# Kernel optimization log

Measured on AMD Instinct MI355X. Metric: run time of the kernel, lower is better.

Reference implementation:

```python
"""Hybrid bidirectional encoder layer with parallel head groups (Hymba-style).

Each layer:
  mixing sub-layer (sandwich RMSNorm): one combined input projection whose columns are
  partitioned into [q | k | v] for 2-D neighbourhood attention heads (NATTEN style,
  learned 2-D relative position bias) and [x | gate] for a bidirectional RG-LRU
  (Griffin recurrent block: centred width-4 depthwise conv, forward + backward RG-LRU
  scans with separate gate / decay parameters, summed, times GeLU gate). Each group's
  output is RMS-normalised, concatenated and sent through one output projection.
  channel sub-layer (sandwich RMSNorm): dense SwiGLU FFN.
  per-layer input embedding (Gemma-3n style): p[i] projected to D_MODEL, gated by a
  sigmoid of the (normalised) residual stream, RMS-normalised, added to the residual.

Inputs:  x (BATCH, SEQ, D_MODEL), p (DEPTH, BATCH, SEQ, 256), per-layer weights stacked
         on a leading DEPTH axis.
Output:  (BATCH, SEQ, D_MODEL).
"""
import jax, jax.numpy as jnp
from jax import lax

D_MODEL = 2048
BATCH = 4
SEQ = 8192
DEPTH = 1

GRID_W = 64
D_ATTN = D_MODEL // 2
HEAD_DIM = 128
N_ATTN_HEADS = D_ATTN // HEAD_DIM
WIN_R = 8
WIN_C = 16
D_REC = D_MODEL - D_ATTN
REC_BLOCKS = 8
REC_BLOCK_W = D_REC // REC_BLOCKS
CONV_W = 4
C_RG = 8.0
D_IN_PROJ = 3 * D_ATTN + 2 * D_REC
D_FF = -(-8 * D_MODEL // (3 * 256)) * 256
D_PLE = 256
EPS = 1e-6
NEG_INF = -1e9


def rms_norm(x, g):
    x32 = x.astype(jnp.float32)
    y = x32 * lax.rsqrt(jnp.mean(x32 * x32, axis=-1, keepdims=True) + EPS)
    return (y * g.astype(jnp.float32)).astype(x.dtype)


def neighborhood_attention(q, k, v, rpb):
    """q, k, v: (B, S, H, Dh); rpb: (H, 2*WIN_R-1, 2*WIN_C-1). Returns (B, S, H*Dh)."""
    B, S, H, Dh = q.shape
    rows = S // GRID_W
    kr = min(WIN_R, rows)
    cols = jnp.arange(GRID_W)
    cstart = jnp.clip(cols - WIN_C // 2, 0, GRID_W - WIN_C)
    col_ok = (cols[None, :] >= cstart[:, None]) & (cols[None, :] < cstart[:, None] + WIN_C)
    dc_idx = jnp.clip(cols[None, :] - cols[:, None] + WIN_C - 1, 0, 2 * WIN_C - 2)
    bias_col = jnp.where(col_ok[None, None], rpb.astype(jnp.float32)[:, :, dc_idx], NEG_INF)
    scale = HEAD_DIM ** -0.5
    qg = (q * scale).reshape(B, rows, GRID_W, H, Dh)
    kg = k.reshape(B, rows, GRID_W, H, Dh)
    vg = v.reshape(B, rows, GRID_W, H, Dh)

    def row_block(r):
        rstart = jnp.clip(r - kr // 2, 0, rows - kr)
        q_r = lax.dynamic_index_in_dim(qg, r, axis=1, keepdims=False)
        k_r = lax.dynamic_slice_in_dim(kg, rstart, kr, axis=1)
        v_r = lax.dynamic_slice_in_dim(vg, rstart, kr, axis=1)
        dr_idx = rstart + jnp.arange(kr) - r + WIN_R - 1
        bias = jnp.take(bias_col, dr_idx, axis=1)
        s = jnp.einsum('bqhd,bkwhd->bhkqw', q_r, k_r,
                       preferred_element_type=jnp.float32) + bias
        pr = jax.nn.softmax(s, axis=(2, 4)).astype(v.dtype)
        return jnp.einsum('bhkqw,bkwhd->bqhd', pr, v_r)

    out = lax.map(row_block, jnp.arange(rows))
    return out.transpose(1, 0, 2, 3, 4).reshape(B, S, H * Dh)


def linear_scan(a, b):
    """h_t = a_t * h_{t-1} + b_t along axis 1, h_{-1} = 0."""
    def combine(l, r):
        return (l[0] * r[0], r[0] * l[1] + r[1])
    return lax.associative_scan(combine, (a, b), axis=1)[1]


def rglru_bidirectional(xr, conv_w, conv_b, w_a, b_a, w_i, b_i, lam):
    """xr: (B, S, D_REC); conv_w (CONV_W, D_REC); gate weights (2, NB, BW, BW); lam (2, D_REC)."""
    B, S, _ = xr.shape
    left = CONV_W // 2
    xp = jnp.pad(xr, ((0, 0), (left, CONV_W - 1 - left), (0, 0)))
    xc = conv_b + xp[:, 0:S] * conv_w[0]
    for j in range(1, CONV_W):
        xc = xc + xp[:, j:j + S] * conv_w[j]
    xb = xc.reshape(B, S, REC_BLOCKS, REC_BLOCK_W)
    r_gate = jax.nn.sigmoid(
        jnp.einsum('bsnc,zncd->zbsnd', xb, w_a).reshape(2, B, S, D_REC) + b_a[:, None, None, :])
    i_gate = jax.nn.sigmoid(
        jnp.einsum('bsnc,zncd->zbsnd', xb, w_i).reshape(2, B, S, D_REC) + b_i[:, None, None, :])
    log_a = -C_RG * r_gate.astype(jnp.float32) * jax.nn.softplus(-lam.astype(jnp.float32))[:, None, None, :]
    a = jnp.exp(log_a)
    bterm = jnp.sqrt(-jnp.expm1(2.0 * log_a)) * i_gate.astype(jnp.float32) * xc.astype(jnp.float32)[None]
    h_fwd = linear_scan(a[0], bterm[0])
    h_bwd = jnp.flip(linear_scan(jnp.flip(a[1], axis=1), jnp.flip(bterm[1], axis=1)), axis=1)
    return (h_fwd + h_bwd).astype(xr.dtype)


def setup_inputs(seed: int = 0) -> dict:
    key = jax.random.key(seed)
    ks = jax.random.split(key, 32)
    f32 = jnp.float32

    def nrm(k, shape, scale):
        return jax.random.normal(k, shape, f32) * scale

    def gain(k, n):
        return 1.0 + 0.02 * jax.random.normal(k, (DEPTH, n), f32)

    u = jax.random.uniform(ks[10], (DEPTH, 2, D_REC), f32, minval=0.9, maxval=0.999)
    a0 = u ** (1.0 / C_RG)
    lam = jnp.log(a0) - jnp.log1p(-a0)
    return {
        "x": nrm(ks[0], (BATCH, SEQ, D_MODEL), 1.0),
        "p": nrm(ks[1], (DEPTH, BATCH, SEQ, D_PLE), 1.0),
        "g_mix_pre": gain(ks[2], D_MODEL),
        "w_in": nrm(ks[3], (DEPTH, D_MODEL, D_IN_PROJ), D_MODEL ** -0.5),
        "rpb": nrm(ks[4], (DEPTH, N_ATTN_HEADS, 2 * WIN_R - 1, 2 * WIN_C - 1), 0.02),
        "conv_w": nrm(ks[5], (DEPTH, CONV_W, D_REC), CONV_W ** -0.5),
        "conv_b": nrm(ks[6], (DEPTH, D_REC), 0.01),
        "w_rg_a": nrm(ks[7], (DEPTH, 2, REC_BLOCKS, REC_BLOCK_W, REC_BLOCK_W), REC_BLOCK_W ** -0.5),
        "b_rg_a": nrm(ks[8], (DEPTH, 2, D_REC), 0.01),
        "w_rg_i": nrm(ks[9], (DEPTH, 2, REC_BLOCKS, REC_BLOCK_W, REC_BLOCK_W), REC_BLOCK_W ** -0.5),
        "b_rg_i": nrm(ks[11], (DEPTH, 2, D_REC), 0.01),
        "lam": lam,
        "g_attn_out": gain(ks[12], D_ATTN),
        "g_rec_out": gain(ks[13], D_REC),
        "w_out": nrm(ks[14], (DEPTH, D_ATTN + D_REC, D_MODEL), (D_ATTN + D_REC) ** -0.5),
        "g_mix_post": gain(ks[15], D_MODEL),
        "g_ffn_pre": gain(ks[16], D_MODEL),
        "w_ffn_gate": nrm(ks[17], (DEPTH, D_MODEL, D_FF), D_MODEL ** -0.5),
        "w_ffn_up": nrm(ks[18], (DEPTH, D_MODEL, D_FF), D_MODEL ** -0.5),
        "w_ffn_down": nrm(ks[19], (DEPTH, D_FF, D_MODEL), D_FF ** -0.5),
        "g_ffn_post": gain(ks[20], D_MODEL),
        "g_ple_pre": gain(ks[21], D_MODEL),
        "w_ple_gate": nrm(ks[22], (DEPTH, D_MODEL, D_MODEL), D_MODEL ** -0.5),
        "w_ple_proj": nrm(ks[23], (DEPTH, D_PLE, D_MODEL), D_PLE ** -0.5),
        "g_ple_post": gain(ks[24], D_MODEL),
    }


def reference(x, p, g_mix_pre, w_in, rpb, conv_w, conv_b, w_rg_a, b_rg_a, w_rg_i, b_rg_i,
              lam, g_attn_out, g_rec_out, w_out, g_mix_post, g_ffn_pre, w_ffn_gate,
              w_ffn_up, w_ffn_down, g_ffn_post, g_ple_pre, w_ple_gate, w_ple_proj, g_ple_post):
    B, S, _ = x.shape
    h = x
    for i in range(DEPTH):
        hn = rms_norm(h, g_mix_pre[i])
        u = hn @ w_in[i]
        q, k, v, xr, yg = jnp.split(
            u, [D_ATTN, 2 * D_ATTN, 3 * D_ATTN, 3 * D_ATTN + D_REC], axis=-1)
        attn = neighborhood_attention(
            q.reshape(B, S, N_ATTN_HEADS, HEAD_DIM),
            k.reshape(B, S, N_ATTN_HEADS, HEAD_DIM),
            v.reshape(B, S, N_ATTN_HEADS, HEAD_DIM), rpb[i])
        rec = rglru_bidirectional(xr, conv_w[i], conv_b[i], w_rg_a[i], b_rg_a[i],
                                  w_rg_i[i], b_rg_i[i], lam[i]) * jax.nn.gelu(yg)
        mixed = jnp.concatenate(
            [rms_norm(attn, g_attn_out[i]), rms_norm(rec, g_rec_out[i])], axis=-1) @ w_out[i]
        h = h + rms_norm(mixed, g_mix_post[i])
        fn = rms_norm(h, g_ffn_pre[i])
        ff = (jax.nn.silu(fn @ w_ffn_gate[i]) * (fn @ w_ffn_up[i])) @ w_ffn_down[i]
        h = h + rms_norm(ff, g_ffn_post[i])
        gate = jax.nn.sigmoid(rms_norm(h, g_ple_pre[i]) @ w_ple_gate[i])
        ple = p[i] @ w_ple_proj[i]
        h = h + rms_norm(gate * ple, g_ple_post[i])
    return h
```

## Files before the change

### kernel.hip

```cpp
#include <hip/hip_runtime.h>
#include <hip/hip_cooperative_groups.h>
#include <cstdio>
namespace cg = cooperative_groups;

#ifndef MK_ONE_LAUNCH
#define MK_ONE_LAUNCH 1
#endif
#ifndef PH_MASK
#define PH_MASK 0xFFF
#endif
#define PH_ON(k) ((PH_MASK >> (k)) & 1)
#ifndef DUP_MASK
#define DUP_MASK 0x0
#endif
#define NREP(k) (1 + ((DUP_MASK >> (k)) & 1))
#ifndef NAIVE_ATTN
#define NAIVE_ATTN 0
#endif

#define LAS __attribute__((address_space(3)))
typedef unsigned short bf16_t;
typedef short bf16x8 __attribute__((ext_vector_type(8)));
typedef short s16x4 __attribute__((ext_vector_type(4)));
typedef float f32x4 __attribute__((ext_vector_type(4)));
// ... 146 lines not shown
    for (int i = 0; i < 2; ++i) { int R, C; stage_rc(tid * 16 + i * 8192, R, C); const int Rb = Epi::PERM ? ((R & ~31) + perm32(R & 31)) : R;
        voffA[i] = (unsigned)(R * K + C) * 2u; voffB[i] = (unsigned)(Rb * K + C) * 2u; }
    const size_t kstep = (size_t)(BK * 2);
    const size_t hstep = (size_t)HALF * K * 2;
    const size_t tstep = 2 * hstep;
    const unsigned ldsw = (unsigned)wid * 1024u;
    const int aoff = lds_byte(wr * 64 + fr, fq * 8), boff = lds_byte(wc * 32 + fr, fq * 8);
#define PG8_SA(b, h) (((b) * 2 + (h)) * HTB)
#define PG8_SB(b, h) ((4 + (b) * 2 + (h)) * HTB)
#define PG8_STAGE(bufoff, gbase, voff) do { _Pragma("unroll") for (int _i = 0; _i < 2; ++_i) \
        __builtin_amdgcn_global_load_lds((const unsigned*)((const char*)(gbase) + (voff)[_i]), (LAS unsigned*)(lds + (bufoff) + ldsw + _i * 8192), 16, 0, 0); } while (0)
#define PG8_LDA(dst, b, h) do { _Pragma("unroll") for (int m = 0; m < 4; ++m) _Pragma("unroll") for (int k = 0; k < 2; ++k) dst[m][k] = *(const LAS bf16x8*)(lds + PG8_SA(b, h) + aoff + m * 2048 + k * 1024); } while (0)
#define PG8_LDB(dst, b, h) do { _Pragma("unroll") for (int n = 0; n < 2; ++n) _Pragma("unroll") for (int k = 0; k < 2; ++k) dst[n][k] = *(const LAS bf16x8*)(lds + PG8_SB(b, h) + boff + n * 2048 + k * 1024); } while (0)
#define PG8_MMA(ai, bj, At, Bt) do { __builtin_amdgcn_s_setprio(1); _Pragma("unroll") for (int m = 0; m < 4; ++m) _Pragma("unroll") for (int n = 0; n < 2; ++n) _Pragma("unroll") for (int k = 0; k < 2; ++k) \
        acc[ai][bj][m][n] = __builtin_amdgcn_mfma_f32_16x16x32_bf16(Bt[n][k], At[m][k], acc[ai][bj][m][n], 0, 0, 0); __builtin_amdgcn_s_setprio(0); } while (0)
#define PG8_WAIT_V(n) asm volatile("s_waitcnt vmcnt(" #n ")" ::: "memory")
#define PG8_WAIT_L(n) asm volatile("s_waitcnt lgkmcnt(" #n ")" ::: "memory")
#define PG8_BAR __builtin_amdgcn_s_barrier()
#define PG8_SCHED __builtin_amdgcn_sched_barrier(0)
    Unit cur, nxt; int ui = 0;
    if (!S.next(0, cur)) return;
    f32x4 acc[2][2][4][2];
#pragma unroll
    for (int a = 0; a < 2; ++a)
#pragma unroll
        for (int b = 0; b < 2; ++b)
#pragma unroll
            for (int m = 0; m < 4; ++m)
#pragma unroll
                for (int n = 0; n < 2; ++n) acc[a][b][m][n] = (f32x4){0.f, 0.f, 0.f, 0.f};
    bf16x8 At[4][2], B0[2][2], B1[2][2];
    const char* cA = (const char*)g.A + (size_t)cur.pm * tstep; const char* cB = (const char*)g.Bt + (size_t)cur.pn * tstep;
    PG8_STAGE(PG8_SB(0, 0), cB, voffB); PG8_STAGE(PG8_SA(0, 0), cA, voffA); PG8_STAGE(PG8_SB(0, 1), cB + hstep, voffB); PG8_STAGE(PG8_SA(0, 1), cA + hstep, voffA);
    if (wr == 1) PG8_BAR;
    PG8_WAIT_V(4); PG8_BAR;
    PG8_STAGE(PG8_SB(1, 0), cB + kstep, voffB); PG8_STAGE(PG8_SA(1, 0), cA + kstep, voffA); PG8_STAGE(PG8_SB(1, 1), cB + hstep + kstep, voffB);
    PG8_WAIT_V(6); PG8_BAR;
    for (;;) {
        const bool has_next = S.next(ui + 1, nxt);
        const char* nA = has_next ? (const char*)g.A + (size_t)nxt.pm * tstep : cA; const char* nB = has_next ? (const char*)g.Bt + (size_t)nxt.pn * tstep : cB;
        for (int t = 0; t < nt; t += 2) {
            const bool last = (t == nt - 2);
            const char* a1 = cA + (size_t)(t + 1) * kstep;
            const char* a2 = last ? nA : cA + (size_t)(t + 2) * kstep; const char* b2 = last ? nB : cB + (size_t)(t + 2) * kstep;
            const char* a3 = a2 + kstep; const char* b3 = b2 + kstep;
            PG8_LDB(B0, 0, 0); PG8_SCHED; PG8_LDA(At, 0, 0); PG8_STAGE(PG8_SA(1, 1), a1 + hstep, voffA);
            PG8_WAIT_L(8); PG8_BAR; PG8_WAIT_L(0); PG8_MMA(0, 0, At, B0); PG8_BAR; PG8_SCHED;
            PG8_LDB(B1, 0, 1); PG8_STAGE(PG8_SB(0, 0), b2, voffB);
            PG8_BAR; PG8_WAIT_L(0); PG8_MMA(0, 1, At, B1); PG8_BAR;
            PG8_LDA(At, 0, 1); PG8_STAGE(PG8_SA(0, 0), a2, voffA);
            PG8_BAR; PG8_WAIT_L(0); PG8_MMA(1, 0, At, B0); PG8_BAR; PG8_SCHED;
            PG8_STAGE(PG8_SB(0, 1), b2 + hstep, voffB);
            PG8_WAIT_V(6); PG8_BAR; PG8_MMA(1, 1, At, B1); PG8_BAR;
            PG8_LDB(B0, 1, 0); PG8_SCHED; PG8_LDA(At, 1, 0); PG8_STAGE(PG8_SA(0, 1), a2 + hstep, voffA);
            PG8_WAIT_L(8); PG8_BAR; PG8_WAIT_L(0); PG8_MMA(0, 0, At, B0); PG8_BAR; PG8_SCHED;
            PG8_LDB(B1, 1, 1); PG8_STAGE(PG8_SB(1, 0), b3, voffB);
            PG8_BAR; PG8_WAIT_L(0); PG8_MMA(0, 1, At, B1); PG8_BAR;
            PG8_LDA(At, 1, 1); PG8_STAGE(PG8_SA(1, 0), a3, voffA);
            PG8_BAR; PG8_WAIT_L(0); PG8_MMA(1, 0, At, B0); PG8_BAR; PG8_SCHED;
            PG8_STAGE(PG8_SB(1, 1), b3 + hstep, voffB);
            PG8_WAIT_V(6); PG8_BAR; PG8_MMA(1, 1, At, B1); PG8_BAR;
        }
        E(acc, cur, wr, wc, fr, fq);
        if (!has_next) break;
#pragma unroll
        for (int a = 0; a < 2; ++a)
#pragma unroll
            for (int b = 0; b < 2; ++b)
#pragma unroll
                for (int m = 0; m < 4; ++m)
#pragma unroll
                    for (int n = 0; n < 2; ++n) acc[a][b][m][n] = (f32x4){0.f, 0.f, 0.f, 0.f};
        cur = nxt; cA = nA; cB = nB; ++ui;
    }
    PG8_WAIT_V(0);
    if (wr == 0) PG8_BAR;
    PG8_BAR;
#undef PG8_SA
#undef PG8_SB
#undef PG8_STAGE
#undef PG8_LDA
#undef PG8_LDB
#undef PG8_MMA
#undef PG8_WAIT_V
#undef PG8_WAIT_L
#undef PG8_BAR
#undef PG8_SCHED
}
}

__device__ __forceinline__ void p0_transpose_item(const float* W, int N, bf16_t* WT, int ldk, int k0, int n0, long dst_row0, LAS float* scr, int lane, const float* gk = nullptr) {
#pragma unroll 8
    for (int i = 0; i < 32; ++i) { const int kk = 2 * i + (lane >> 5); scr[kk * 33 + (lane & 31)] = W[(size_t)(k0 + kk) * N + n0 + (lane & 31)] * (gk ? gk[k0 + kk] : 1.0f); }
    asm volatile("s_waitcnt lgkmcnt(0)" ::: "memory");
    const int c = lane & 7;
#pragma unroll
    for (int j = 0; j < 4; ++j) { const int n = (lane >> 3) + 8 * j; const LAS float* s = scr + (8 * c) * 33 + n;
        u32x4 o; o.x = cvt_pk_bf16(s[0 * 33], s[1 * 33]); o.y = cvt_pk_bf16(s[2 * 33], s[3 * 33]); o.z = cvt_pk_bf16(s[4 * 33], s[5 * 33]); o.w = cvt_pk_bf16(s[6 * 33], s[7 * 33]);
        *(u32x4*)(WT + (size_t)(dst_row0 + n) * ldk + k0 + 8 * c) = o; }
    asm volatile("s_waitcnt lgkmcnt(0)" ::: "memory");
}

__device__ __forceinline__ void p0_phase(const Args& a, LAS unsigned char* lds, int tid, int wid, int lane) {
    unsigned char* ws = a.ws;
    LAS float* scr = (LAS float*)(lds + wid * 16384);
    const int gw = blockIdx.x * 8 + wid, NGW = gridDim.x * 8;
    constexpr int I_IN = 32 * 160, I_OUT = 32 * 64, I_G = 32 * 176, I_U = I_G, I_D = 88 * 64, I_PG = 32 * 64, I_PP = 4 * 64, I_RG = 32 * 8;
    constexpr int NITEMS = I_IN + I_OUT + I_G + I_U + I_D + I_PG + I_PP + I_RG;
    for (int it = gw; it < NITEMS; it += NGW) {
        int r = it;
        if (r < I_IN) { const int kb = r / 160, nb = r % 160; p0_transpose_item(a.in[3], DIN, (bf16_t*)(ws + WS_WIN), DM, kb * 64, nb * 32, nb * 32, scr, lane); continue; } r -= I_IN;
        if (r < I_OUT) { const int kb = r / 64, nb = r % 64; p0_transpose_item(a.in[14], DM, (bf16_t*)(ws + WS_WOUT), DM, kb * 64, nb * 32, nb * 32, scr, lane); continue; } r -= I_OUT;
        if (r < I_G) { const int kb = r / 176, nb = r % 176, n0 = nb * 32; p0_transpose_item(a.in[17], DFF, (bf16_t*)(ws + WS_WGU), DM, kb * 64, n0, (n0 >> 7) * 256 + (n0 & 127), scr, lane, a.in[16]); continue; } r -= I_G;
        if (r < I_U) { const int kb = r / 176, nb = r % 176, n0 = nb * 32; p0_transpose_item(a.in[18], DFF, (bf16_t*)(ws + WS_WGU), DM, kb * 64, n0, (n0 >> 7) * 256 + 128 + (n0 & 127), scr, lane, a.in[16]); continue; } r -= I_U;
        if (r < I_D) { const int kb = r / 64, nb = r % 64; p0_transpose_item(a.in[19], DM, (bf16_t*)(ws + WS_WD), DFF, kb * 64, nb * 32, nb * 32, scr, lane); continue; } r -= I_D;
        if (r < I_PG) { const int kb = r / 64, nb = r % 64; p0_transpose_item(a.in[22], DM, (bf16_t*)(ws + WS_WPG), DM, kb * 64, nb * 32, nb * 32, scr, lane, a.in[21]); continue; } r -= I_PG;
        if (r < I_PP) { const int kb = r / 64, nb = r % 64; p0_transpose_item(a.in[23], DM, (bf16_t*)(ws + WS_WPP), DPLE, kb * 64, nb * 32, nb * 32, scr, lane); continue; } r -= I_PP;
        { const int mat = r >> 3, sub = r & 7, kb = sub >> 2, nb = sub & 3; const int zn = mat & 15, z = zn >> 3, n = zn & 7, ty = (mat >> 4) * 2 + z;
          const float* src = (mat < 16 ? a.in[7] : a.in[9]) + (size_t)zn * 16384;
          p0_transpose_item(src, 128, (bf16_t*)(ws + WS_WG), 128, kb * 64, nb * 32, n * 512 + ty * 128 + nb * 32, scr, lane); }
    }
    const float* x = a.in[0]; const float* g = a.in[2]; bf16_t* XN = (bf16_t*)(ws + WS_XN);
    for (int m = gw; m < MTOK; m += NGW) {
        const f32x4* xr = (const f32x4*)(x + (size_t)m * DM);
        f32x4 v[8]; float s = 0.f;
#pragma unroll
        for (int j = 0; j < 8; ++j) { v[j] = xr[j * 64 + lane]; s += (v[j].x * v[j].x + v[j].y * v[j].y) + (v[j].z * v[j].z + v[j].w * v[j].w); }
        const float rs = rsqrtf(wave_sum(s) * (1.f / DM) + EPS);
        u32x2* o = (u32x2*)(XN + (size_t)m * DM);
#pragma unroll
        for (int j = 0; j < 8; ++j) { const f32x4 gv = ((const f32x4*)g)[j * 64 + lane]; u32x2 w; w.x = cvt_pk_bf16(v[j].x * rs * gv.x, v[j].y * rs * gv.y); w.y = cvt_pk_bf16(v[j].z * rs * gv.z, v[j].w * rs * gv.w); o[j * 64 + lane] = w; }
    }
    const f32x4* p4 = (const f32x4*)a.in[1]; u32x2* pb = (u32x2*)(ws + WS_PB);
    for (size_t i = (size_t)blockIdx.x * 512 + tid; i < (size_t)MTOK * DPLE / 4; i += (size_t)gridDim.x * 512) { const f32x4 v = p4[i]; u32x2 w; w.x = cvt_pk_bf16(v.x, v.y); w.y = cvt_pk_bf16(v.z, v.w); pb[i] = w; }
}

__device__ __forceinline__ void attn_phase(const Args& a, LAS unsigned char* lds, int tid, int wid, int lane) {
    const bf16_t* U = (const bf16_t*)(a.ws + WS_U); bf16_t* A2 = (bf16_t*)(a.ws + WS_A2); float* patt = (float*)(a.ws + WS_PATT);
    LAS float* rp = (LAS float*)(lds + 65536);
    for (int i = tid; i < 8 * 15 * 31; i += 512) rp[i] = a.in[4][i];
    __syncthreads();
    const int qb = wid & 3, hh = wid >> 2, l15 = lane & 15, lq = lane >> 4;
    const unsigned vbase = (unsigned)wid * 8192u;
    const unsigned traddr = vbase + (unsigned)((4 * lq + (l15 >> 2)) * 256 + (4 * (lane & 3)) * 2);
    const float LOG2E = 1.4426950408889634f, SC = 0.08838834764831845f * 1.4426950408889634f;
    for (int it = blockIdx.x; it < 512; it += gridDim.x) {
        const int b = it >> 7, r = it & 127;
        const int rstart = min(max(r - 4, 0), 120);
        const int kc0 = min(max(16 * qb - 8, 0), 32);
        const int qcol = 16 * qb + l15, cstart = min(max(qcol - 8, 0), 48);
        const size_t tokq = (size_t)b * SEQ + r * 64 + qcol;
        for (int hi = 0; hi < 4; ++hi) {
            const int h = 2 * hi + hh;
            bf16x8 qf[4]; { const bf16_t* qp = U + tokq * DIN + h * 128 + lq * 32;
#pragma unroll
                for (int ks = 0; ks < 4; ++ks) qf[ks] = *(const bf16x8*)(qp + ks * 8); }
            f32x4 sT[16];
#pragma unroll
            for (int Tg = 0; Tg < 4; ++Tg) {
                bf16x8 kf[4][4];
#pragma unroll
                for (int tt = 0; tt < 4; ++tt) { const int T = Tg * 4 + tt;
                    const bf16_t* kp = U + ((size_t)b * SEQ + (rstart + (T >> 1)) * 64 + kc0 + 16 * (T & 1) + l15) * DIN + 1024 + h * 128 + lq * 32;
#pragma unroll
                    for (int ks = 0; ks < 4; ++ks) kf[tt][ks] = *(const bf16x8*)(kp + ks * 8); }
#pragma unroll
                for (int tt = 0; tt < 4; ++tt) { f32x4 s_ = (f32x4){0.f, 0.f, 0.f, 0.f};
#pragma unroll
                    for (int ks = 0; ks < 4; ++ks) s_ = __builtin_amdgcn_mfma_f32_16x16x32_bf16(kf[tt][ks], qf[ks], s_, 0, 0, 0);
                    sT[Tg * 4 + tt] = s_; }
                __builtin_amdgcn_sched_barrier(0);
            }
            float mx = -1e30f;
#pragma unroll
            for (int T = 0; T < 16; ++T) {
                const int dr = rstart + (T >> 1) - r + 7;
#pragma unroll
                for (int j = 0; j < 4; ++j) {
                    const int kc = kc0 + 16 * (T & 1) + 4 * lq + j; const bool valid = (kc >= cstart) && (kc < cstart + 16);
                    const int dc = min(max(kc - qcol + 15, 0), 30);
                    const float bias = rp[(h * 15 + dr) * 31 + dc];
                    const float t = valid ? (sT[T][j] * SC + bias * LOG2E) : -1e30f;
                    sT[T][j] = t; mx = fmaxf(mx, t);
                }
            }
            mx = fmaxf(mx, __shfl_xor(mx, 16)); mx = fmaxf(mx, __shfl_xor(mx, 32));
            float sum = 0.f;
#pragma unroll
            for (int T = 0; T < 16; ++T)
#pragma unroll
                for (int j = 0; j < 4; ++j) { const float p = __builtin_amdgcn_exp2f(sT[T][j] - mx); sT[T][j] = p; sum += p; }
            sum += __shfl_xor(sum, 16); sum += __shfl_xor(sum, 32);
            union PF { u32x4 u; bf16x8 v; }; PF pf[8];
#pragma unroll
            for (int kr = 0; kr < 8; ++kr) {
                pf[kr].u.x = cvt_pk_bf16(sT[2 * kr][0], sT[2 * kr][1]); pf[kr].u.y = cvt_pk_bf16(sT[2 * kr][2], sT[2 * kr][3]);
                pf[kr].u.z = cvt_pk_bf16(sT[2 * kr + 1][0], sT[2 * kr + 1][1]); pf[kr].u.w = cvt_pk_bf16(sT[2 * kr + 1][2], sT[2 * kr + 1][3]); }
            f32x4 oT[8];
#pragma unroll
            for (int dt = 0; dt < 8; ++dt) oT[dt] = (f32x4){0.f, 0.f, 0.f, 0.f};
            u32x4 vst[8];
            { const bf16_t* vp = U + ((size_t)b * SEQ + rstart * 64 + kc0) * DIN + 2048 + h * 128;
#pragma unroll
              for (int jj = 0; jj < 8; ++jj) { const int c = jj * 64 + lane; vst[jj] = *(const u32x4*)(vp + (size_t)(c >> 4) * DIN + (c & 15) * 8); } }
#pragma unroll
            for (int kr = 0; kr < 8; ++kr) {
#pragma unroll
                for (int jj = 0; jj < 8; ++jj) { const int c = jj * 64 + lane; *(LAS u32x4*)(lds + vbase + (c >> 4) * 256 + (c & 15) * 16) = vst[jj]; }
                if (kr < 7) { const bf16_t* vp = U + ((size_t)b * SEQ + (rstart + kr + 1) * 64 + kc0) * DIN + 2048 + h * 128;
#pragma unroll
                    for (int jj = 0; jj < 8; ++jj) { const int c = jj * 64 + lane; vst[jj] = *(const u32x4*)(vp + (size_t)(c >> 4) * DIN + (c & 15) * 8); } }
                s16x4 t0, t1, t2, t3, t4, t5, t6, t7, t8, t9, t10, t11, t12, t13, t14, t15;
                asm volatile("s_waitcnt lgkmcnt(0)\n\t"
                             "ds_read_b64_tr_b16 %0, %16 offset:0\n\t"   "ds_read_b64_tr_b16 %1, %16 offset:4096\n\t"
                             "ds_read_b64_tr_b16 %2, %16 offset:32\n\t"  "ds_read_b64_tr_b16 %3, %16 offset:4128\n\t"
                             "ds_read_b64_tr_b16 %4, %16 offset:64\n\t"  "ds_read_b64_tr_b16 %5, %16 offset:4160\n\t"
                             "ds_read_b64_tr_b16 %6, %16 offset:96\n\t"  "ds_read_b64_tr_b16 %7, %16 offset:4192\n\t"
                             "ds_read_b64_tr_b16 %8, %16 offset:128\n\t" "ds_read_b64_tr_b16 %9, %16 offset:4224\n\t"
                             "ds_read_b64_tr_b16 %10, %16 offset:160\n\t" "ds_read_b64_tr_b16 %11, %16 offset:4256\n\t"
                             "ds_read_b64_tr_b16 %12, %16 offset:192\n\t" "ds_read_b64_tr_b16 %13, %16 offset:4288\n\t"
                             "ds_read_b64_tr_b16 %14, %16 offset:224\n\t" "ds_read_b64_tr_b16 %15, %16 offset:4320\n\t"
                             "s_waitcnt lgkmcnt(0)"
                             : "=&v"(t0), "=&v"(t1), "=&v"(t2), "=&v"(t3), "=&v"(t4), "=&v"(t5), "=&v"(t6), "=&v"(t7),
                               "=&v"(t8), "=&v"(t9), "=&v"(t10), "=&v"(t11), "=&v"(t12), "=&v"(t13), "=&v"(t14), "=&v"(t15)
                             : "v"(traddr) : "memory");
#define PV_MMA(dt, lo, hi) { bf16x8 vf; vf[0] = lo[0]; vf[1] = lo[1]; vf[2] = lo[2]; vf[3] = lo[3]; vf[4] = hi[0]; vf[5] = hi[1]; vf[6] = hi[2]; vf[7] = hi[3]; \
                    oT[dt] = __builtin_amdgcn_mfma_f32_16x16x32_bf16(vf, pf[kr].v, oT[dt], 0, 0, 0); }
                PV_MMA(0, t0, t1) PV_MMA(1, t2, t3) PV_MMA(2, t4, t5) PV_MMA(3, t6, t7) PV_MMA(4, t8, t9) PV_MMA(5, t10, t11) PV_MMA(6, t12, t13) PV_MMA(7, t14, t15)
#undef PV_MMA
            }
            const float inv = 1.0f / sum; float ss = 0.f;
            bf16_t* op = A2 + tokq * DM + h * 128 + 4 * lq;
#pragma unroll
            for (int dt = 0; dt < 8; ++dt) { const f32x4 o = oT[dt] * inv; ss += (o[0] * o[0] + o[1] * o[1]) + (o[2] * o[2] + o[3] * o[3]);
                u32x2 w; w.x = cvt_pk_bf16(o[0], o[1]); w.y = cvt_pk_bf16(o[2], o[3]); *(u32x2*)(op + 16 * dt) = w; }
            ss += __shfl_xor(ss, 16); ss += __shfl_xor(ss, 32);
            if (lq == 0) patt[tokq * 8 + h] = ss;
        }
    }
    __syncthreads();
}

__device__ __forceinline__ void attn_phase_naive(const Args& a, int wid, int lane) {
    const bf16_t* U = (const bf16_t*)(a.ws + WS_U); bf16_t* A2 = (bf16_t*)(a.ws + WS_A2); float* patt = (float*)(a.ws + WS_PATT);
    const float* rpb = a.in[4];
    const int gw = blockIdx.x * 8 + wid, NGW = gridDim.x * 8;
    for (int wi = gw; wi < MTOK * 8; wi += NGW) {
        const int h = wi & 7, tok = wi >> 3, b = tok >> 13, s = tok & 8191, r = s >> 6, qcol = s & 63;
        const int rstart = min(max(r - 4, 0), 120), cstart = min(max(qcol - 8, 0), 48);
        const unsigned qw = *(const unsigned*)(U + (size_t)tok * DIN + h * 128 + 2 * lane);
        const float q0 = bf_lo(qw) * 0.08838834764831845f, q1 = bf_hi(qw) * 0.08838834764831845f;
        float mx = -1e30f, l = 0.f, o0 = 0.f, o1 = 0.f;
        for (int kr = 0; kr < 8; ++kr)
            for (int kc = 0; kc < 16; ++kc) {
                const size_t kt = (size_t)b * SEQ + (rstart + kr) * 64 + cstart + kc;
                const unsigned kw = *(const unsigned*)(U + kt * DIN + 1024 + h * 128 + 2 * lane);
                const unsigned vw = *(const unsigned*)(U + kt * DIN + 2048 + h * 128 + 2 * lane);
                float d = wave_sum(q0 * bf_lo(kw) + q1 * bf_hi(kw));
                d += rpb[(h * 15 + (rstart + kr - r + 7)) * 31 + (cstart + kc - qcol + 15)];
                const float nm = fmaxf(mx, d), sc = __expf(mx - nm), p = __expf(d - nm);
                l = l * sc + p; o0 = o0 * sc + p * bf_lo(vw); o1 = o1 * sc + p * bf_hi(vw); mx = nm;
            }
        o0 /= l; o1 /= l;
        *(unsigned*)(A2 + (size_t)tok * DM + h * 128 + 2 * lane) = cvt_pk_bf16(o0, o1);
        const float ss = wave_sum(o0 * o0 + o1 * o1);
        if (lane == 0) patt[(size_t)tok * 8 + h] = ss;
    }
}

template <bool FINAL>
__device__ __forceinline__ void rglru_phase(const Args& a, LAS unsigned char* lds, int tid, int wid, int lane) {
    const bf16_t* U = (const bf16_t*)(a.ws + WS_U); bf16_t* A2 = (bf16_t*)(a.ws + WS_A2); float* prec = (float*)(a.ws + WS_PREC);
    float* sumr = (float*)(a.ws + WS_SUM); const bf16_t* WG = (const bf16_t*)(a.ws + WS_WG);
    const float* conv_w = a.in[5]; const float* conv_b = a.in[6]; const float* b_a = a.in[8]; const float* b_i = a.in[10]; const float* lam = a.in[11];
    constexpr int XC_OFF = 0, YG_OFF = 34816, REC_OFF = 69632, RS = 272;
    const int cgp0 = tid & 15, tq0 = tid >> 4, l150 = lane & 15, lq0 = lane >> 4;
    for (int it = blockIdx.x; it < 2048; it += gridDim.x) {
        int cgp = cgp0, tq = tq0, l15 = l150, lq = lq0;
        asm volatile("" : "+v"(cgp), "+v"(tq), "+v"(l15), "+v"(lq));
        const int n = it & 7, c = (it >> 3) & 63, b = it >> 9, t0 = c * 128;
        {
            const int chb = n * 128 + cgp * 8;
            float xin[7][8];
#pragma unroll
            for (int rr = 0; rr < 7; ++rr) { const int ts = t0 + 4 * tq - 2 + rr;
                u32x4 v = (u32x4){0u, 0u, 0u, 0u};
                if (ts >= 0 && ts < SEQ) v = *(const u32x4*)(U + ((size_t)b * SEQ + ts) * DIN + 3072 + chb);
                xin[rr][0] = bf_lo(v.x); xin[rr][1] = bf_hi(v.x); xin[rr][2] = bf_lo(v.y); xin[rr][3] = bf_hi(v.y); xin[rr][4] = bf_lo(v.z); xin[rr][5] = bf_hi(v.z); xin[rr][6] = bf_lo(v.w); xin[rr][7] = bf_hi(v.w); }
            float cw[4][8], cb[8];
#pragma unroll
            for (int j = 0; j < 4; ++j) { const f32x4 w0 = *(const f32x4*)(conv_w + j * DREC + chb), w1 = *(const f32x4*)(conv_w + j * DREC + chb + 4);
                cw[j][0] = w0.x; cw[j][1] = w0.y; cw[j][2] = w0.z; cw[j][3] = w0.w; cw[j][4] = w1.x; cw[j][5] = w1.y; cw[j][6] = w1.z; cw[j][7] = w1.w; }
            { const f32x4 w0 = *(const f32x4*)(conv_b + chb), w1 = *(const f32x4*)(conv_b + chb + 4); cb[0] = w0.x; cb[1] = w0.y; cb[2] = w0.z; cb[3] = w0.w; cb[4] = w1.x; cb[5] = w1.y; cb[6] = w1.z; cb[7] = w1.w; }
#pragma unroll
            for (int i = 0; i < 4; ++i) { float o[8];
#pragma unroll
                for (int e = 0; e < 8; ++e) o[e] = cb[e] + cw[0][e] * xin[i][e] + cw[1][e] * xin[i + 1][e] + cw[2][e] * xin[i + 2][e] + cw[3][e] * xin[i + 3][e];
                u32x4 w; w.x = cvt_pk_bf16(o[0], o[1]); w.y = cvt_pk_bf16(o[2], o[3]); w.z = cvt_pk_bf16(o[4], o[5]); w.w = cvt_pk_bf16(o[6], o[7]);
                *(LAS u32x4*)(lds + XC_OFF + (4 * tq + i) * RS + cgp * 16) = w; }
            if (FINAL) {
#pragma unroll
                for (int i = 0; i < 4; ++i) { const u32x4 v = *(const u32x4*)(U + ((size_t)b * SEQ + t0 + 4 * tq + i) * DIN + 4096 + chb); *(LAS u32x4*)(lds + YG_OFF + (4 * tq + i) * RS + cgp * 16) = v; }
            }
        }
        __syncthreads();
        const int chl = 16 * wid + l15, gch = n * 128 + chl;
        float cend[2], ptot[2];
        f32x4 hs[8];
#pragma unroll
        for (int dir = 0; dir < 2; ++dir) {
            f32x4 acc[2][8];
#pragma unroll
            for (int ty = 0; ty < 2; ++ty)
#pragma unroll
                for (int mt = 0; mt < 8; ++mt) acc[ty][mt] = (f32x4){0.f, 0.f, 0.f, 0.f};
#pragma unroll
            for (int ks = 0; ks < 4; ++ks) {
                bf16x8 af[8];
#pragma unroll
                for (int mt = 0; mt < 8; ++mt) af[mt] = *(const LAS bf16x8*)(lds + XC_OFF + (16 * mt + l15) * RS + (ks * 32 + lq * 8) * 2);
#pragma unroll
                for (int ty = 0; ty < 2; ++ty) { const bf16x8 wf = *(const bf16x8*)(WG + (size_t)(n * 512 + (ty * 2 + dir) * 128 + chl) * 128 + ks * 32 + lq * 8);
#pragma unroll
                    for (int mt = 0; mt < 8; ++mt) acc[ty][mt] = __builtin_amdgcn_mfma_f32_16x16x32_bf16(af[mt], wf, acc[ty][mt], 0, 0, 0); }
            }
            __builtin_amdgcn_sched_barrier(0);
            const float ba = b_a[dir * DREC + gch], bi = b_i[dir * DREC + gch];
            const float kf = 8.0f * log1pf(expf(-lam[dir * DREC + gch]));
#pragma unroll
            for (int mt = 0; mt < 8; ++mt) {
#pragma unroll
                for (int r = 0; r < 4; ++r) {
                    const int tt = 16 * mt + 4 * lq + r;
                    const float xcv = bf1(*(const LAS unsigned short*)(lds + XC_OFF + tt * RS + chl * 2));
                    const float rg = fast_sigmoid(acc[0][mt][r] + ba), ig = fast_sigmoid(acc[1][mt][r] + bi), av = __expf(-kf * rg);
                    acc[0][mt][r] = av; acc[1][mt][r] = sqrtf(fmaxf(1.0f - av * av, 0.f)) * ig * xcv;
                }
                __builtin_amdgcn_sched_barrier(0);
            }
            __builtin_amdgcn_sched_barrier(0);
            float cr = 0.f;
            if (FINAL) {
                float P = 1.f, H = 0.f;
                if (dir == 0) { const int lo = lq * 16, hi = min(lo + 16, c);
                    for (int cc = lo; cc < hi; ++cc) { const float* sp = sumr + ((size_t)((b * 64 + cc) * 2 + 0) * 2) * 1024 + gch; const float A = sp[0], Hc = sp[1024]; H = A * H + Hc; P *= A; }
#pragma unroll
                    for (int g = 0; g < 4; ++g) { const float Pg = __shfl(P, g * 16 + l15), Hg = __shfl(H, g * 16 + l15); cr = Pg * cr + Hg; } }
                else { const int lo = max(lq * 16, c + 1), hi = lq * 16 + 16;
                    for (int cc = hi - 1; cc >= lo; --cc) { const float* sp = sumr + ((size_t)((b * 64 + cc) * 2 + 1) * 2) * 1024 + gch; const float A = sp[0], Hc = sp[1024]; H = A * H + Hc; P *= A; }
#pragma unroll
                    for (int g = 3; g >= 0; --g) { const float Pg = __shfl(P, g * 16 + l15), Hg = __shfl(H, g * 16 + l15); cr = Pg * cr + Hg; } }
            }
            __builtin_amdgcn_sched_barrier(0);
            float pt = 1.f;
            if (dir == 0) {
#pragma unroll
                for (int mt = 0; mt < 8; ++mt) {
                    float H = 0.f, P = 1.f, hl[4], pl[4];
#pragma unroll
                    for (int r = 0; r < 4; ++r) { H = acc[0][mt][r] * H + acc[1][mt][r]; P *= acc[0][mt][r]; hl[r] = H; pl[r] = P; }
                    const float P0 = __shfl(P, l15), H0 = __shfl(H, l15), P1 = __shfl(P, 16 + l15), H1 = __shfl(H, 16 + l15), P2 = __shfl(P, 32 + l15), H2 = __shfl(H, 32 + l15), P3 = __shfl(P, 48 + l15), H3 = __shfl(H, 48 + l15);
                    const float c0 = cr, c1 = P0 * c0 + H0, c2 = P1 * c1 + H1, c3 = P2 * c2 + H2, c4 = P3 * c3 + H3;
                    if (FINAL) { const float mine = lq == 0 ? c0 : (lq == 1 ? c1 : (lq == 2 ? c2 : c3));
#pragma unroll
                        for (int r = 0; r < 4; ++r) hs[mt][r] = hl[r] + pl[r] * mine; }
                    else pt *= (P0 * P1) * (P2 * P3);
                    cr = c4;
                }
            } else {
#pragma unroll
                for (int mt = 7; mt >= 0; --mt) {
                    float H = 0.f, P = 1.f, hl[4], pl[4];
#pragma unroll
                    for (int r = 3; r >= 0; --r) { H = acc[0][mt][r] * H + acc[1][mt][r]; P *= acc[0][mt][r]; hl[r] = H; pl[r] = P; }
                    const float P0 = __shfl(P, l15), H0 = __shfl(H, l15), P1 = __shfl(P, 16 + l15), H1 = __shfl(H, 16 + l15), P2 = __shfl(P, 32 + l15), H2 = __shfl(H, 32 + l15), P3 = __shfl(P, 48 + l15), H3 = __shfl(H, 48 + l15);
                    const float c3 = cr, c2 = P3 * c3 + H3, c1 = P2 * c2 + H2, c0 = P1 * c1 + H1, cn = P0 * c0 + H0;
                    if (FINAL) { const float mine = lq == 0 ? c0 : (lq == 1 ? c1 : (lq == 2 ? c2 : c3));
#pragma unroll
                        for (int r = 0; r < 4; ++r) hs[mt][r] += hl[r] + pl[r] * mine; }
                    else pt *= (P0 * P1) * (P2 * P3);
                    cr = cn;
                }
            }
            cend[dir] = cr; ptot[dir] = pt;
            __builtin_amdgcn_sched_barrier(0);
        }
        if (!FINAL) {
            if (lq == 0) { float* sp = sumr + ((size_t)((b * 64 + c) * 2 + 0) * 2) * 1024 + gch; sp[0] = ptot[0]; sp[1024] = cend[0]; sp[2048] = ptot[1]; sp[3072] = cend[1]; }
            __syncthreads();
        } else {
#pragma unroll
            for (int mt = 0; mt < 8; ++mt) {
#pragma unroll
                for (int r = 0; r < 4; ++r) { const int tt = 16 * mt + 4 * lq + r;
                    const float y = bf1(*(const LAS unsigned short*)(lds + YG_OFF + tt * RS + chl * 2));
                    const float z = 0.7978845608028654f * (y + 0.044715f * y * y * y);
                    const float gl = y * fast_sigmoid(2.0f * z);
                    const float v = hs[mt][r] * gl;
                    *(LAS unsigned short*)(lds + REC_OFF + tt * RS + chl * 2) = (unsigned short)(cvt_pk_bf16(v, 0.f) & 0xffffu); }
                __builtin_amdgcn_sched_barrier(0);
            }
            __syncthreads();
            { const int tok = tid >> 2, qtr = tid & 3; float ss = 0.f;
              bf16_t* dst = A2 + ((size_t)b * SEQ + t0 + tok) * DM + DATT + n * 128 + qtr * 32;
#pragma unroll
              for (int j = 0; j < 4; ++j) { const u32x4 v = *(const LAS u32x4*)(lds + REC_OFF + tok * RS + qtr * 64 + j * 16);
                  const float e0 = bf_lo(v.x), e1 = bf_hi(v.x), e2 = bf_lo(v.y), e3 = bf_hi(v.y), e4 = bf_lo(v.z), e5 = bf_hi(v.z), e6 = bf_lo(v.w), e7 = bf_hi(v.w);
                  ss += (e0 * e0 + e1 * e1) + (e2 * e2 + e3 * e3) + (e4 * e4 + e5 * e5) + (e6 * e6 + e7 * e7);
                  *(u32x4*)(dst + j * 8) = v; }
              ss += __shfl_xor(ss, 1); ss += __shfl_xor(ss, 2);
              if (qtr == 0) prec[((size_t)b * SEQ + t0 + tok) * 8 + n] = ss; }
            __syncthreads();
        }
    }
}

__device__ __forceinline__ void fixup_phase(const Args& a, int wid, int lane) {
    bf16_t* A2 = (bf16_t*)(a.ws + WS_A2); const float* patt = (const float*)(a.ws + WS_PATT); const float* prec = (const float*)(a.ws + WS_PREC);
    const float* ga = a.in[12]; const float* gr = a.in[13];
    const int gw = blockIdx.x * 8 + wid, NGW = gridDim.x * 8;
    for (int m = gw; m < MTOK; m += NGW) {
        float pv = (lane < 8) ? patt[(size_t)m * 8 + lane] : ((lane < 16) ? prec[(size_t)m * 8 + lane - 8] : 0.f);
        pv += __shfl_xor(pv, 1); pv += __shfl_xor(pv, 2); pv += __shfl_xor(pv, 4);
        const float ssa = __shfl(pv, 0), ssr = __shfl(pv, 8);
        const float rsa = rsqrtf(ssa * (1.f / DATT) + EPS), rsr = rsqrtf(ssr * (1.f / DREC) + EPS);
        u32x4* row = (u32x4*)(A2 + (size_t)m * DM);
#pragma unroll
        for (int j = 0; j < 4; ++j) { const int ci = j * 64 + lane; const u32x4 v = row[ci];
            const float rs = (j < 2) ? rsa : rsr; const float* gp = (j < 2) ? (ga + ci * 8) : (gr + (ci - 128) * 8);
            const f32x4 g0 = *(const f32x4*)gp, g1 = *(const f32x4*)(gp + 4);
            u32x4 w; w.x = cvt_pk_bf16(bf_lo(v.x) * rs * g0.x, bf_hi(v.x) * rs * g0.y); w.y = cvt_pk_bf16(bf_lo(v.y) * rs * g0.z, bf_hi(v.y) * rs * g0.w);
            w.z = cvt_pk_bf16(bf_lo(v.z) * rs * g1.x, bf_hi(v.z) * rs * g1.y); w.w = cvt_pk_bf16(bf_lo(v.w) * rs * g1.z, bf_hi(v.w) * rs * g1.w);
            row[ci] = w; }
    }
}

template <int MODE>
__device__ __forceinline__ void epass_phase(const Args& a, const float* g_post, float* rsq, int wid, int lane) {
    const bf16_t* Y = (const bf16_t*)(a.ws + WS_Y); const float* part = (const float*)(a.ws + WS_PART); bf16_t* HB = (bf16_t*)(a.ws + WS_XN); float* out = a.out; const float* x = a.in[0];
    const int gw = blockIdx.x * 8 + wid, NGW = gridDim.x * 8;
    for (int m = gw; m < MTOK; m += NGW) {
        float pv = part[(size_t)m * 32 + (lane & 31)];
#pragma unroll
        for (int o = 1; o < 32; o <<= 1) pv += __shfl_xor(pv, o);
        const float rs = rsqrtf(pv * (1.f / DM) + EPS);
        const u32x2* yr = (const u32x2*)(Y + (size_t)m * DM); u32x2* hb = (u32x2*)(HB + (size_t)m * DM);
        f32x4 h[8]; float s2 = 0.f;
#pragma unroll
        for (int j = 0; j < 8; ++j) { f32x4 hv;
            if (MODE == 0) hv = ((const f32x4*)(x + (size_t)m * DM))[j * 64 + lane];
            else { const u32x2 hw = hb[j * 64 + lane]; hv.x = bf_lo(hw.x); hv.y = bf_hi(hw.x); hv.z = bf_lo(hw.y); hv.w = bf_hi(hw.y); }
            const u32x2 yv = yr[j * 64 + lane]; const f32x4 g = ((const f32x4*)g_post)[j * 64 + lane];
            f32x4 o; o.x = hv.x + bf_lo(yv.x) * rs * g.x; o.y = hv.y + bf_hi(yv.x) * rs * g.y; o.z = hv.z + bf_lo(yv.y) * rs * g.z; o.w = hv.w + bf_hi(yv.y) * rs * g.w;
            h[j] = o; s2 += (o.x * o.x + o.y * o.y) + (o.z * o.z + o.w * o.w); }
        if (MODE == 2) { f32x4* orow = (f32x4*)(out + (size_t)m * DM);
#pragma unroll
            for (int j = 0; j < 8; ++j) orow[j * 64 + lane] = h[j]; }
        else {
#pragma unroll
            for (int j = 0; j < 8; ++j) { u32x2 w; w.x = cvt_pk_bf16(h[j].x, h[j].y); w.y = cvt_pk_bf16(h[j].z, h[j].w); hb[j * 64 + lane] = w; }
            const float rs2 = rsqrtf(wave_sum(s2) * (1.f / DM) + EPS);
            if (lane == 0) rsq[m] = rs2; }
    }
}

__global__ void __launch_bounds__(512) fwd_kernel(Args a) {
    extern __shared__ __attribute__((aligned(16))) unsigned char lds_raw[];
    LAS unsigned char* lds = (LAS unsigned char*)lds_raw;
    const int tid = threadIdx.x, wid = __builtin_amdgcn_readfirstlane(tid >> 6), lane = tid & 63;
    unsigned char* ws = a.ws;
    const int lo = a.ph_lo, hi = a.ph_hi;
#define IN(k) (lo <= (k) && (k) < hi && PH_ON(k))
#define SEAM(k) do { if (lo <= (k) && (k) + 1 < hi) cg::this_grid().sync(); } while (0)
#define PHASE(k, ...) do { if (IN(k)) { __VA_ARGS__ } if (NREP(k) > 1) { if (IN(k)) { __VA_ARGS__ } } } while (0)
    PHASE(0, p0_phase(a, lds, tid, wid, lane););
    SEAM(0);
    PHASE(1,
        for (int gi = 0; gi < 2; ++gi) {
            pg8::Gemm g{(const bf16_t*)(ws + (gi ? WS_PB : WS_XN)), (const bf16_t*)(ws + (gi ? WS_WPP : WS_WIN)), MTOK, gi ? DM : DIN, gi ? DPLE : DM}; pg8::StaticOrder S; S.init(MTOK, gi ? DM : DIN, gridDim.x, blockIdx.x);
            pg8::EpiStore E{(bf16_t*)(ws + (gi ? WS_PLE : WS_U)), gi ? DM : DIN}; pg8::gemm_phase(lds, g, S, E); }
    );
    SEAM(1);
    PHASE(2,
        if (NAIVE_ATTN) attn_phase_naive(a, wid, lane); else attn_phase(a, lds, tid, wid, lane);
        rglru_phase<false>(a, lds, tid, wid, lane);
    );
    SEAM(2);
    PHASE(3, rglru_phase<true>(a, lds, tid, wid, lane););
    SEAM(3);
    PHASE(4, fixup_phase(a, wid, lane););
    SEAM(4);
    PHASE(5, pg8::Gemm g{(const bf16_t*)(ws + WS_A2), (const bf16_t*)(ws + WS_WOUT), MTOK, DM, DM}; pg8::StaticOrder S; S.init(MTOK, DM, gridDim.x, blockIdx.x);
        pg8::EpiStoreSS E{(bf16_t*)(ws + WS_Y), DM, (float*)(ws + WS_PART)}; pg8::gemm_phase(lds, g, S, E););
    SEAM(5);
    PHASE(6, epass_phase<0>(a, a.in[15], (float*)(ws + WS_RSQ), wid, lane););
    SEAM(6);
    PHASE(7, pg8::Gemm g{(const bf16_t*)(ws + WS_XN), (const bf16_t*)(ws + WS_WGU), MTOK, 2 * DFF, DM}; pg8::StaticOrder S; S.init(MTOK, 2 * DFF, gridDim.x, blockIdx.x);
        pg8::EpiSwiglu E{(bf16_t*)(ws + WS_ACT), DFF, (const float*)(ws + WS_RSQ)}; pg8::gemm_phase(lds, g, S, E););
    SEAM(7);
    PHASE(8, pg8::Gemm g{(const bf16_t*)(ws + WS_ACT), (const bf16_t*)(ws + WS_WD), MTOK, DM, DFF}; pg8::StaticOrder S; S.init(MTOK, DM, gridDim.x, blockIdx.x);
        pg8::EpiStoreSS E{(bf16_t*)(ws + WS_Y), DM, (float*)(ws + WS_PART)}; pg8::gemm_phase(lds, g, S, E););
    SEAM(8);
    PHASE(9, epass_phase<1>(a, a.in[20], (float*)(ws + WS_RSQ) + MTOK, wid, lane););
    SEAM(9);
    PHASE(10, pg8::Gemm g{(const bf16_t*)(ws + WS_XN), (const bf16_t*)(ws + WS_WPG), MTOK, DM, DM}; pg8::StaticOrder S; S.init(MTOK, DM, gridDim.x, blockIdx.x);
        pg8::EpiPleGate E{(bf16_t*)(ws + WS_Y), DM, (const bf16_t*)(ws + WS_PLE), (float*)(ws + WS_PART), (const float*)(ws + WS_RSQ) + MTOK}; pg8::gemm_phase(lds, g, S, E););
    SEAM(10);
    PHASE(11, epass_phase<2>(a, a.in[24], nullptr, wid, lane););
#undef IN
#undef SEAM
#undef PHASE
}

extern "C" void kernel_launch(void* const* d_in, const int* in_sizes, int n_in, void* d_out, int out_size, void* d_ws, size_t ws_size, hipStream_t stream) {
    static int grid = 0;
    if (grid == 0) {
        int dev = 0, cus = 0;
        if (hipGetDevice(&dev) != hipSuccess || hipDeviceGetAttribute(&cus, hipDeviceAttributeMultiprocessorCount, dev) != hipSuccess) { fprintf(stderr, "device query failed\n"); grid = -1; return; }
        if (hipFuncSetAttribute((const void*)fwd_kernel, hipFuncAttributeMaxDynamicSharedMemorySize, LDS_BYTES) != hipSuccess) { fprintf(stderr, "hipFuncSetAttribute failed\n"); grid = -1; return; }
        int per_cu = 0;
        if (hipOccupancyMaxActiveBlocksPerMultiprocessor(&per_cu, (const void*)fwd_kernel, 512, LDS_BYTES) != hipSuccess || per_cu < 1) { fprintf(stderr, "occupancy query: %d\n", per_cu); per_cu = 1; }
        (void)hipGetLastError();
        grid = cus;
        if (ws_size < 968 * MiB) fprintf(stderr, "workspace too small: %zu\n", ws_size);
    }
    if (grid < 0) return;
    Args a{};
    for (int i = 0; i < 25; ++i) a.in[i] = (const float*)d_in[i];
    a.out = (float*)d_out; a.ws = (unsigned char*)d_ws;
#if MK_ONE_LAUNCH
    a.ph_lo = 0; a.ph_hi = NPH;
    void* args[] = {&a};
    hipError_t e = hipLaunchCooperativeKernel((const void*)fwd_kernel, dim3(grid), dim3(512), args, LDS_BYTES, stream);
    if (e != hipSuccess) fprintf(stderr, "cooperative launch failed: %s (grid %d)\n", hipGetErrorString(e), grid);
#else
    for (int ph = 0; ph < NPH; ++ph) { a.ph_lo = ph; a.ph_hi = ph + 1; hipLaunchKernelGGL(fwd_kernel, dim3(grid), dim3(512), LDS_BYTES, stream, a); }
#endif
}
```

Measured before the change: 4.359 ms.

## Triple-buffer K and V global loads in neighbourhood attention phase

Restructures the QK^T loop into eight groups of two tiles with a three-deep rotating register buffer, so the K loads for group Tg+2 are issued before the MFMAs of group Tg. The V loads feeding the LDS transpose get the same triple buffering with a prefetch distance of two rows. The Q/K per-lane k-slice layout also changes from contiguous 32-element chunks to interleaved 8-element strides, which keeps the dot product the same. The goal is to hide global load latency behind matrix work, at the cost of more VGPR pressure and possibly lower occupancy. A DUP_ATTN debug macro is also added to run the attention phase twice for timing.

```diff
diff --git a/kernel.hip b/kernel.hip
--- a/kernel.hip
+++ b/kernel.hip
@@ -322,25 +322,27 @@
         const size_t tokq = (size_t)b * SEQ + r * 64 + qcol;
         for (int hi = 0; hi < 4; ++hi) {
             const int h = 2 * hi + hh;
-            bf16x8 qf[4]; { const bf16_t* qp = U + tokq * DIN + h * 128 + lq * 32;
-#pragma unroll
-                for (int ks = 0; ks < 4; ++ks) qf[ks] = *(const bf16x8*)(qp + ks * 8); }
+            bf16x8 qf[4]; { const bf16_t* qp = U + tokq * DIN + h * 128 + lq * 8;
+#pragma unroll
+                for (int ks = 0; ks < 4; ++ks) qf[ks] = *(const bf16x8*)(qp + ks * 32); }
             f32x4 sT[16];
-#pragma unroll
-            for (int Tg = 0; Tg < 4; ++Tg) {
-                bf16x8 kf[4][4];
-#pragma unroll
-                for (int tt = 0; tt < 4; ++tt) { const int T = Tg * 4 + tt;
-                    const bf16_t* kp = U + ((size_t)b * SEQ + (rstart + (T >> 1)) * 64 + kc0 + 16 * (T & 1) + l15) * DIN + 1024 + h * 128 + lq * 32;
-#pragma unroll
-                    for (int ks = 0; ks < 4; ++ks) kf[tt][ks] = *(const bf16x8*)(kp + ks * 8); }
-#pragma unroll
-                for (int tt = 0; tt < 4; ++tt) { f32x4 s_ = (f32x4){0.f, 0.f, 0.f, 0.f};
-#pragma unroll
-                    for (int ks = 0; ks < 4; ++ks) s_ = __builtin_amdgcn_mfma_f32_16x16x32_bf16(kf[tt][ks], qf[ks], s_, 0, 0, 0);
-                    sT[Tg * 4 + tt] = s_; }
+            bf16x8 kf[3][2][4];
+#define LOADK(buf, Tg_) do { _Pragma("unroll") for (int tt = 0; tt < 2; ++tt) { const int T = (Tg_) * 2 + tt; \
+                const bf16_t* kp = U + ((size_t)b * SEQ + (rstart + (T >> 1)) * 64 + kc0 + 16 * (T & 1) + l15) * DIN + 1024 + h * 128 + lq * 8; \
+                _Pragma("unroll") for (int ks = 0; ks < 4; ++ks) kf[buf][tt][ks] = *(const bf16x8*)(kp + ks * 32); } } while (0)
+            LOADK(0, 0); LOADK(1, 1);
+#pragma unroll
+            for (int Tg = 0; Tg < 8; ++Tg) {
+                if (Tg < 6) LOADK((Tg + 2) % 3, Tg + 2);
                 __builtin_amdgcn_sched_barrier(0);
-            }
+#pragma unroll
+                for (int tt = 0; tt < 2; ++tt) { f32x4 s_ = (f32x4){0.f, 0.f, 0.f, 0.f};
+#pragma unroll
+                    for (int ks = 0; ks < 4; ++ks) s_ = __builtin_amdgcn_mfma_f32_16x16x32_bf16(kf[Tg % 3][tt][ks], qf[ks], s_, 0, 0, 0);
+                    sT[Tg * 2 + tt] = s_; }
+                __builtin_amdgcn_sched_barrier(0);
+            }
+#undef LOADK
             float mx = -1e30f;
 #pragma unroll
             for (int T = 0; T < 16; ++T) {
@@ -369,17 +371,15 @@
             f32x4 oT[8];
 #pragma unroll
             for (int dt = 0; dt < 8; ++dt) oT[dt] = (f32x4){0.f, 0.f, 0.f, 0.f};
-            u32x4 vst[8];
-            { const bf16_t* vp = U + ((size_t)b * SEQ + rstart * 64 + kc0) * DIN + 2048 + h * 128;
-#pragma unroll
-              for (int jj = 0; jj < 8; ++jj) { const int c = jj * 64 + lane; vst[jj] = *(const u32x4*)(vp + (size_t)(c >> 4) * DIN + (c & 15) * 8); } }
+            u32x4 vst[3][8];
+#define LOADV(buf, kr_) do { const bf16_t* vp = U + ((size_t)b * SEQ + (rstart + (kr_)) * 64 + kc0) * DIN + 2048 + h * 128; \
+                _Pragma("unroll") for (int jj = 0; jj < 8; ++jj) { const int c = jj * 64 + lane; vst[buf][jj] = *(const u32x4*)(vp + (size_t)(c >> 4) * DIN + (c & 15) * 8); } } while (0)
+            LOADV(0, 0); LOADV(1, 1);
 #pragma unroll
             for (int kr = 0; kr < 8; ++kr) {
 #pragma unroll
-                for (int jj = 0; jj < 8; ++jj) { const int c = jj * 64 + lane; *(LAS u32x4*)(lds + vbase + (c >> 4) * 256 + (c & 15) * 16) = vst[jj]; }
-                if (kr < 7) { const bf16_t* vp = U + ((size_t)b * SEQ + (rstart + kr + 1) * 64 + kc0) * DIN + 2048 + h * 128;
-#pragma unroll
-                    for (int jj = 0; jj < 8; ++jj) { const int c = jj * 64 + lane; vst[jj] = *(const u32x4*)(vp + (size_t)(c >> 4) * DIN + (c & 15) * 8); } }
+                for (int jj = 0; jj < 8; ++jj) { const int c = jj * 64 + lane; *(LAS u32x4*)(lds + vbase + (c >> 4) * 256 + (c & 15) * 16) = vst[kr % 3][jj]; }
+                if (kr < 6) { __builtin_amdgcn_sched_barrier(0); LOADV((kr + 2) % 3, kr + 2); __builtin_amdgcn_sched_barrier(0); }
                 s16x4 t0, t1, t2, t3, t4, t5, t6, t7, t8, t9, t10, t11, t12, t13, t14, t15;
                 asm volatile("s_waitcnt lgkmcnt(0)\n\t"
                              "ds_read_b64_tr_b16 %0, %16 offset:0\n\t"   "ds_read_b64_tr_b16 %1, %16 offset:4096\n\t"
@@ -399,6 +399,7 @@
                 PV_MMA(0, t0, t1) PV_MMA(1, t2, t3) PV_MMA(2, t4, t5) PV_MMA(3, t6, t7) PV_MMA(4, t8, t9) PV_MMA(5, t10, t11) PV_MMA(6, t12, t13) PV_MMA(7, t14, t15)
 #undef PV_MMA
             }
+#undef LOADV
             const float inv = 1.0f / sum; float ss = 0.f;
             bf16_t* op = A2 + tokq * DM + h * 128 + 4 * lq;
 #pragma unroll
@@ -653,6 +654,9 @@
     SEAM(1);
     PHASE(2,
         if (NAIVE_ATTN) attn_phase_naive(a, wid, lane); else attn_phase(a, lds, tid, wid, lane);
+#ifdef DUP_ATTN
+        attn_phase(a, lds, tid, wid, lane);
+#endif
         rglru_phase<false>(a, lds, tid, wid, lane);
     );
     SEAM(2);
```

New measurement: 4.347 ms. Within noise of the previous version (-0.3%).
